# Performance work log

Measured on AMD Instinct MI355X. Metric: run time of the kernel, lower is better.

The kernel has to match this reference:

```python
"""Bidirectional hybrid encoder trunk: DEPTH post-norm (DeepNorm) layers, each with
(1) an adaLN-modulated hybrid token mixer made of parallel head groups, [dilated-mixture
ALiBi attention | bidirectional S5 diagonal state space + GLU], concatenated into one output
projection, and (2) an adaLN-modulated squared-ReLU MLP.

Inputs:  x (BATCH, SEQ, D_MODEL) float32, c (BATCH, D_MODEL) float32 conditioning vector,
         plus per-layer parameters stacked on a leading DEPTH axis.
Output:  (BATCH, SEQ, D_MODEL) float32.
"""
import math
import jax, jax.numpy as jnp
from jax import lax

D_MODEL = 2048
BATCH = 4
SEQ = 8192
DEPTH = 4

ATTN_WIDTH = D_MODEL // 2
HEAD_DIM = 64
N_ATTN_HEADS = ATTN_WIDTH // HEAD_DIM
ATTN_PATTERNS = ((128, 1), (512, 4), (2048, 16))
SSM_WIDTH = D_MODEL - ATTN_WIDTH
SSM_GROUP = 16
SSM_STATE = 64
N_SSM_GROUPS = SSM_WIDTH // SSM_GROUP
IN_WIDTH = 3 * ATTN_WIDTH + SSM_WIDTH
D_FF = 4 * D_MODEL
DEEPNORM_ALPHA = (2 * DEPTH) ** 0.25
DEEPNORM_BETA = (8 * DEPTH) ** -0.25
LN_EPS = 1e-5
NEG_BIG = -1e30
STEP_MIN = 1e-3
STEP_MAX = 1e-1


def _layer_norm(x, g, b):
    xf = x.astype(jnp.float32)
    mu = xf.mean(-1, keepdims=True)
    var = jnp.square(xf - mu).mean(-1, keepdims=True)
    y = (xf - mu) * lax.rsqrt(var + LN_EPS) * g.astype(jnp.float32) + b.astype(jnp.float32)
    return y.astype(x.dtype)


def _rms_norm(x, g):
    xf = x.astype(jnp.float32)
    y = xf * lax.rsqrt(jnp.square(xf).mean(-1, keepdims=True) + LN_EPS) * g.astype(jnp.float32)
    return y.astype(x.dtype)


def _alibi_slopes(n_heads):
    return jnp.exp2(-8.0 * jnp.arange(1, n_heads + 1, dtype=jnp.float32) / n_heads)


def _dilated_band_attention(q, k, v, window, dilation):
    '''One (window, dilation) pattern. q,k,v: (B,H,S,hd). Each query t attends to t + j*dilation,
    |j| <= window/(2*dilation). Keys gathered by stride: the sequence is viewed as dilation residue
    classes of length S/dilation, inside which the pattern is a banded window handled in blocks.
    Returns normalised output (B,H,S,hd) float32 and log softmax denominator (B,H,S).'''
    bsz, nh, seq, hd = q.shape
    half = window // (2 * dilation)
    length = seq // dilation
    nb = -(-length // half)
    lp = nb * half

    def strided(t):
        return t.reshape(bsz, nh, length, dilation, hd).transpose(0, 1, 3, 2, 4)

    qs, ks, vs = strided(q), strided(k), strided(v)
    qb = jnp.pad(qs, ((0, 0), (0, 0), (0, 0), (0, lp - length), (0, 0))).reshape(
        bsz, nh, dilation, nb, half, hd)

    def band(t):
        tp = jnp.pad(t, ((0, 0), (0, 0), (0, 0), (half, lp - length + half), (0, 0))).reshape(
            bsz, nh, dilation, nb + 2, half, hd)
        return jnp.concatenate([tp[:, :, :, 0:nb], tp[:, :, :, 1:nb + 1], tp[:, :, :, 2:nb + 2]], axis=-2)

    kb, vb = band(ks), band(vs)
    q_pos = jnp.arange(nb)[:, None] * half + jnp.arange(half)[None, :]
    k_pos = jnp.arange(nb)[:, None] * half - half + jnp.arange(3 * half)[None, :]
    rel = jnp.abs(k_pos[:, None, :] - q_pos[:, :, None])
    valid = (rel <= half) & (k_pos[:, None, :] >= 0) & (k_pos[:, None, :] < length)
    slopes = _alibi_slopes(nh)
    bias = -slopes[:, None, None, None, None] * (rel * dilation).astype(jnp.float32)

    scores = jnp.einsum('bhrnqd,bhrnkd->bhrnqk', qb, kb).astype(jnp.float32) * (hd ** -0.5) + bias
    scores = jnp.where(valid, scores, NEG_BIG)
    m = scores.max(-1, keepdims=True)
    p = jnp.exp(scores - m)
    den = p.sum(-1)
    out = jnp.einsum('bhrnqk,bhrnkd->bhrnqd', p, vb.astype(jnp.float32)) / den[..., None]
    lse = m[..., 0] + jnp.log(den)
    out = out.reshape(bsz, nh, dilation, lp, hd)[:, :, :, :length].transpose(0, 1, 3, 2, 4)
    lse = lse.reshape(bsz, nh, dilation, lp)[..., :length].transpose(0, 1, 3, 2)
    return out.reshape(bsz, nh, seq, hd), lse.reshape(bsz, nh, seq)


def _dilated_mixture_attention(q, k, v):
    '''LongNet mixture of dilations: per position, pattern outputs weighted by their softmax
    denominators (softmax over the patterns' log-sum-exp). q,k,v: (B,H,S,hd).'''
    outs, lses = [], []
    for window, dilation in ATTN_PATTERNS:
        o, l = _dilated_band_attention(q, k, v, window, dilation)
        outs.append(o)
        lses.append(l)
    w = jax.nn.softmax(jnp.stack(lses), axis=0)
    return jnp.einsum('pbhs,pbhsd->bhsd', w, jnp.stack(outs))


def _complex_affine_combine(e1, e2):
    a1r, a1i, b1r, b1i = e1
    a2r, a2i, b2r, b2i = e2
    return (a1r * a2r - a1i * a2i,
            a1r * a2i + a1i * a2r,
            a2r * b1r - a2i * b1i + b2r,
            a2r * b1i + a2i * b1r + b2i)


def _s5_bidirectional(u, lam_re, lam_im, log_step, b_re, b_im, c_re, c_im, d_skip):
    '''u: (B,S,SSM_WIDTH). Groups of SSM_GROUP channels drive one SSM_STATE complex diagonal state
    (MIMO). Forward and backward scans with separate Lambda/step/B/C, summed, plus D*u.'''
    bsz, seq, _ = u.shape
    f32 = jnp.float32
    ug = u.reshape(bsz, seq, N_SSM_GROUPS, SSM_GROUP).astype(f32)
    y = ug * d_skip.reshape(N_SSM_GROUPS, SSM_GROUP).astype(f32)
    for direction in range(2):
        step = jnp.exp(log_step[direction].astype(f32))[:, None]
        lr, li = lam_re[direction].astype(f32), lam_im[direction].astype(f32)
        mag = jnp.exp(lr * step)
        a_re, a_im = mag * jnp.cos(li * step), mag * jnp.sin(li * step)
        den = lr * lr + li * li
        coef_re = ((a_re - 1.0) * lr + a_im * li) / den
        coef_im = (a_im * lr - (a_re - 1.0) * li) / den
        br, bi = b_re[direction].astype(f32), b_im[direction].astype(f32)
        bb_re = coef_re[..., None] * br - coef_im[..., None] * bi
        bb_im = coef_re[..., None] * bi + coef_im[..., None] * br
        bu_re = jnp.einsum('bsgc,gpc->bsgp', ug, bb_re)
        bu_im = jnp.einsum('bsgc,gpc->bsgp', ug, bb_im)
        shape = bu_re.shape
        elems = (jnp.broadcast_to(a_re, shape), jnp.broadcast_to(a_im, shape), bu_re, bu_im)
        _, _, x_re, x_im = lax.associative_scan(_complex_affine_combine, elems,
                                                reverse=(direction == 1), axis=1)
        y = (y + jnp.einsum('bsgp,gcp->bsgc', x_re, c_re[direction].astype(f32))
             - jnp.einsum('bsgp,gcp->bsgc', x_im, c_im[direction].astype(f32)))
    return y.reshape(bsz, seq, SSM_WIDTH).astype(u.dtype)


def _hybrid_mixer(h, w_in, lam_re, lam_im, log_step, b_re, b_im, c_re, c_im, d_skip,
                  w_glu, b_glu, g_attn, g_ssm, w_out):
    bsz, seq, _ = h.shape
    proj = h @ w_in
    q = proj[..., :ATTN_WIDTH]
    k = proj[..., ATTN_WIDTH:2 * ATTN_WIDTH]
    v = proj[..., 2 * ATTN_WIDTH:3 * ATTN_WIDTH]
    u = proj[..., 3 * ATTN_WIDTH:]

    def heads(t):
        return t.reshape(bsz, seq, N_ATTN_HEADS, HEAD_DIM).transpose(0, 2, 1, 3)

    attn = _dilated_mixture_attention(heads(q), heads(k), heads(v))
    attn = attn.transpose(0, 2, 1, 3).reshape(bsz, seq, ATTN_WIDTH).astype(h.dtype)

    ssm = jax.nn.gelu(_s5_bidirectional(u, lam_re, lam_im, log_step, b_re, b_im, c_re, c_im, d_skip))
    ssm = ssm * jax.nn.sigmoid(ssm @ w_glu + b_glu)

    merged = jnp.concatenate([_rms_norm(attn, g_attn), _rms_norm(ssm, g_ssm)], axis=-1)
    return merged @ w_out


def setup_inputs(seed: int = 0) -> dict:
    key = jax.random.key(seed)
    ks = jax.random.split(key, 24)
    f32 = jnp.float32

    def nrm(k, shape, s):
        return s * jax.random.normal(k, shape, f32)

    lam_shape = (DEPTH, 2, N_SSM_GROUPS, SSM_STATE)
    return {
        'x': nrm(ks[0], (BATCH, SEQ, D_MODEL), 1.0),
        'c': nrm(ks[1], (BATCH, D_MODEL), 1.0),
        'w_ada': nrm(ks[2], (DEPTH, D_MODEL, 6 * D_MODEL), 0.1 * D_MODEL ** -0.5),
        'b_ada': nrm(ks[3], (DEPTH, 6 * D_MODEL), 0.01),
        'w_in': nrm(ks[4], (DEPTH, D_MODEL, IN_WIDTH), D_MODEL ** -0.5),
        'ssm_lam_re': -0.5 * jnp.exp(nrm(ks[5], lam_shape, 0.05)),
        'ssm_lam_im': jnp.pi * jnp.arange(SSM_STATE, dtype=f32) + nrm(ks[6], lam_shape, 0.01),
        'ssm_log_step': jax.random.uniform(ks[7], (DEPTH, 2, N_SSM_GROUPS), f32,
                                           math.log(STEP_MIN), math.log(STEP_MAX)),
        'ssm_b_re': nrm(ks[8], (DEPTH, 2, N_SSM_GROUPS, SSM_STATE, SSM_GROUP), 0.5),
        'ssm_b_im': nrm(ks[9], (DEPTH, 2, N_SSM_GROUPS, SSM_STATE, SSM_GROUP), 0.5),
        'ssm_c_re': nrm(ks[10], (DEPTH, 2, N_SSM_GROUPS, SSM_GROUP, SSM_STATE), (2 * SSM_STATE) ** -0.5),
        'ssm_c_im': nrm(ks[11], (DEPTH, 2, N_SSM_GROUPS, SSM_GROUP, SSM_STATE), (2 * SSM_STATE) ** -0.5),
        'ssm_d': nrm(ks[12], (DEPTH, SSM_WIDTH), 1.0),
        'w_glu': nrm(ks[13], (DEPTH, SSM_WIDTH, SSM_WIDTH), SSM_WIDTH ** -0.5),
        'b_glu': nrm(ks[14], (DEPTH, SSM_WIDTH), 0.01),
        'g_attn': 1.0 + nrm(ks[15], (DEPTH, ATTN_WIDTH), 0.02),
        'g_ssm': 1.0 + nrm(ks[16], (DEPTH, SSM_WIDTH), 0.02),
        'w_out': nrm(ks[17], (DEPTH, D_MODEL, D_MODEL), DEEPNORM_BETA * D_MODEL ** -0.5),
        'ln1_g': 1.0 + nrm(ks[18], (DEPTH, D_MODEL), 0.02),
        'ln1_b': nrm(ks[19], (DEPTH, D_MODEL), 0.02),
        'w_mlp1': nrm(ks[20], (DEPTH, D_MODEL, D_FF), D_MODEL ** -0.5),
        'w_mlp2': nrm(ks[21], (DEPTH, D_FF, D_MODEL), DEEPNORM_BETA * D_FF ** -0.5),
        'ln2_g': 1.0 + nrm(ks[22], (DEPTH, D_MODEL), 0.02),
        'ln2_b': nrm(ks[23], (DEPTH, D_MODEL), 0.02),
    }


def reference(x, c, w_ada, b_ada, w_in, ssm_lam_re, ssm_lam_im, ssm_log_step, ssm_b_re, ssm_b_im,
              ssm_c_re, ssm_c_im, ssm_d, w_glu, b_glu, g_attn, g_ssm, w_out, ln1_g, ln1_b,
              w_mlp1, w_mlp2, ln2_g, ln2_b):
    cond = jax.nn.silu(c)
    for layer in range(DEPTH):
        mods = cond @ w_ada[layer] + b_ada[layer]
        sh1, sc1, g1, sh2, sc2, g2 = jnp.split(mods[:, None, :], 6, axis=-1)
        h = x * (1.0 + sc1) + sh1
        mix = _hybrid_mixer(h, w_in[layer], ssm_lam_re[layer], ssm_lam_im[layer], ssm_log_step[layer],
                            ssm_b_re[layer], ssm_b_im[layer], ssm_c_re[layer], ssm_c_im[layer],
                            ssm_d[layer], w_glu[layer], b_glu[layer], g_attn[layer], g_ssm[layer],
                            w_out[layer])
        x = _layer_norm(DEEPNORM_ALPHA * x + (1.0 + g1) * mix, ln1_g[layer], ln1_b[layer])
        h = x * (1.0 + sc2) + sh2
        ff = jnp.square(jax.nn.relu(h @ w_mlp1[layer])) @ w_mlp2[layer]
        x = _layer_norm(DEEPNORM_ALPHA * x + (1.0 + g2) * ff, ln2_g[layer], ln2_b[layer])
    return x
```

## Files before the change

### kernel.hip

```cpp
#include <hip/hip_runtime.h>
#include <cstdio>
#include <cstdint>
#define GAS __attribute__((address_space(1)))
typedef const __attribute__((address_space(4))) unsigned long long* kargp_t;
__device__ __forceinline__ kargp_t karg() { kargp_t kp = (kargp_t)__builtin_amdgcn_kernarg_segment_ptr(); asm volatile("" : "+s"(kp)); return kp; }
__device__ __forceinline__ const float* IN(int i) { return (const float*)(const GAS float*)karg()[i]; }
__device__ __forceinline__ float* OUTP() { return (float*)(GAS float*)karg()[24]; }
__device__ __forceinline__ unsigned char* WSP() { return (unsigned char*)(GAS unsigned char*)karg()[25]; }
#define WSB(T, off) ((T*)(WSP() + (off)))
__device__ __forceinline__ float fsum_x16x32(float v) {
    { auto r = __builtin_amdgcn_permlane16_swap(__float_as_uint(v), __float_as_uint(v), false, false); v = __uint_as_float(r[0]) + __uint_as_float(r[1]); }
    { auto r = __builtin_amdgcn_permlane32_swap(__float_as_uint(v), __float_as_uint(v), false, false); v = __uint_as_float(r[0]) + __uint_as_float(r[1]); }
    return v;
}
namespace pg8 {
#define PG8_LAS __attribute__((address_space(3)))
typedef unsigned short bf16_t;
typedef short bf16x8 __attribute__((ext_vector_type(8)));
typedef float f32x4 __attribute__((ext_vector_type(4)));
typedef unsigned u32x4 __attribute__((ext_vector_type(4)));
constexpr int BM = 256, BK = 64, HALF = 128, HTB = HALF * BK * 2  , STAGE_BYTES = 8 * HTB, NXCD = 8;

__host__ __device__ __forceinline__ int lds_byte(int r, int c) { const int st = (r >> 4) * 2 + (c >> 5), rr = r & 15, cc = c & 31, ob = rr * 64 + cc * 2; return st * 1024 + (ob ^ (((ob >> 9) & 1) << 5)); }
__host__ __device__ __forceinline__ void stage_rc(int b, int& R, int& C) { const int st = b / 1024, sb = b % 1024, swz = sb ^ (((sb >> 9) & 1) << 5); R = (st >> 1) * 16 + swz / 64; C = (st & 1) * 32 + (swz % 64) / 2; }
__host__ __device__ __forceinline__ int perm32(int rho) { const int n = rho >> 4, i = rho & 15; return 8 * (i >> 2) + 4 * n + (i & 3); }

struct Unit { int pm, pn; };
struct Gemm { const bf16_t* A; const bf16_t* Bt; int K; int ars, aks, ldb; };
__host__ __device__ __forceinline__ Gemm gemm_rm(const bf16_t* A, const bf16_t* Bt, int K) { return Gemm{A, Bt, K, K, 16, K}; }

struct StaticOrder {
    int nM, nN, nwg, G, c, WGM;
    __host__ __device__ void init(int M, int N, int G_, int c_, int wgm = 4) { nM = M / BM; nN = N / BM; nwg = nM * nN; G = G_; c = c_; WGM = wgm; }
    __host__ __device__ bool next(int i, Unit& u) const {
        const long L = (long)i * G + c; if (L >= nwg) return false;
        int wgid = (int)L; { const int q = nwg / NXCD, r = nwg % NXCD, xcd = wgid % NXCD, off = wgid / NXCD; wgid = (xcd < r ? xcd * (q + 1) : r * (q + 1) + (xcd - r) * q) + off; }
        const int nig = WGM * nN, gid = wgid / nig, fm = gid * WGM, gsz = (nM - fm) < WGM ? (nM - fm) : WGM;
        u.pm = fm + ((wgid % nig) % gsz); u.pn = (wgid % nig) / gsz; return true;
    }
    __device__ __forceinline__ void a_ready(const Unit&) const {}
    __device__ __forceinline__ void done(const Unit&) const {}
};

__device__ __forceinline__ unsigned cvt_pk_bf16(float lo, float hi) { unsigned r; asm volatile("v_cvt_pk_bf16_f32 %0, %1, %2" : "=v"(r) : "v"(lo), "v"(hi)); return r; }
typedef float f32x2 __attribute__((ext_vector_type(2)));
template <class E> struct perm2_of { static constexpr bool v = false; };
template <int DPPC> __device__ __forceinline__ u32x4 dpp4(const u32x4& x) { u32x4 r; r.x = (unsigned)__builtin_amdgcn_update_dpp(0, (int)x.x, DPPC, 0xF, 0xF, true); r.y = (unsigned)__builtin_amdgcn_update_dpp(0, (int)x.y, DPPC, 0xF, 0xF, true);
    r.z = (unsigned)__builtin_amdgcn_update_dpp(0, (int)x.z, DPPC, 0xF, 0xF, true); r.w = (unsigned)__builtin_amdgcn_update_dpp(0, (int)x.w, DPPC, 0xF, 0xF, true); return r; }
__device__ __forceinline__ u32x4 sel4(bool c, const u32x4& a, const u32x4& b) { u32x4 r; r.x = c ? a.x : b.x; r.y = c ? a.y : b.y; r.z = c ? a.z : b.z; r.w = c ? a.w : b.w; return r; }
template <int ACT> struct EpiBf16 {
    static constexpr bool PERM = true, AFTER_DRAIN = false; static constexpr bool MIDK = false;
    bf16_t* O; int ldc; int split_cols; size_t split_stride; float scale0;
    __device__ __forceinline__ void operator()(const f32x4 (&acc)[2][2][4][2], const Unit& u, int wr, int wc, int fr, int fq) const {
        const int row0 = u.pm * BM + wr * 64 + fr; int colt = u.pn * BM; bf16_t* base = O;
        float sc = 1.f; if (split_cols) { const int t = colt / split_cols; base += (size_t)t * split_stride; colt -= t * split_cols; if (t == 0) sc = scale0; }
        if constexpr (ACT == 2) {
            const bool even = (fr & 1) == 0;
            const int colA = colt + wc * 64 + 8 * fq + (even ? 0 : 32);
            const long offA = (long)(row0 - (even ? 0 : 1)) * ldc + colA, offB = (long)(row0 + (even ? 1 : 0)) * ldc + colA;
#pragma unroll
            for (int ai = 0; ai < 2; ++ai)
#pragma unroll
                for (int m = 0; m < 4; ++m) { u32x4 w[2];
#pragma unroll
                    for (int bj = 0; bj < 2; ++bj) { f32x4 v0 = acc[ai][bj][m][0], v1 = acc[ai][bj][m][1];
#pragma unroll
                        for (int e = 0; e < 4; ++e) { const float a = fmaxf(v0[e], 0.f), b = fmaxf(v1[e], 0.f); v0[e] = a * a; v1[e] = b * b; }
                        v0 = v0 * sc; v1 = v1 * sc; w[bj].x = cvt_pk_bf16(v0[0], v0[1]); w[bj].y = cvt_pk_bf16(v0[2], v0[3]); w[bj].z = cvt_pk_bf16(v1[0], v1[1]); w[bj].w = cvt_pk_bf16(v1[2], v1[3]); }
                    const u32x4 recv = dpp4<0xB1>(sel4(even, w[1], w[0]));
                    const size_t ro = (size_t)(ai * HALF + m * 16) * ldc;
                    *(u32x4*)(base + offA + ro) = sel4(even, w[0], recv);
                    *(u32x4*)(base + offB + ro) = sel4(even, recv, w[1]); }
        } else {
        const int col0 = colt + wc * 32 + 8 * fq;
#pragma unroll
        for (int ai = 0; ai < 2; ++ai)
#pragma unroll
            for (int m = 0; m < 4; ++m) { bf16_t* rowp = base + (size_t)(row0 + ai * HALF + m * 16) * ldc + col0;
#pragma unroll
                for (int bj = 0; bj < 2; ++bj) { f32x4 v0 = acc[ai][bj][m][0], v1 = acc[ai][bj][m][1];
                    v0 = v0 * sc; v1 = v1 * sc; u32x4 w; w.x = cvt_pk_bf16(v0[0], v0[1]); w.y = cvt_pk_bf16(v0[2], v0[3]); w.z = cvt_pk_bf16(v1[0], v1[1]); w.w = cvt_pk_bf16(v1[2], v1[3]);
                    *(u32x4*)(rowp + bj * HALF) = w; } }
        }
    }
};
template <> struct perm2_of<EpiBf16<2>> { static constexpr bool v = true; };
__device__ __forceinline__ float bf_lo(unsigned w) { return __uint_as_float(w << 16); }
__device__ __forceinline__ float bf_hi(unsigned w) { return __uint_as_float(w & 0xffff0000u); }
typedef _Float16 f16x8 __attribute__((ext_vector_type(8)));
__device__ __forceinline__ u32x4 pack_f16x8(const f32x4& a, const f32x4& b) { f16x8 h = {(_Float16)a[0], (_Float16)a[1], (_Float16)a[2], (_Float16)a[3], (_Float16)b[0], (_Float16)b[1], (_Float16)b[2], (_Float16)b[3]}; return __builtin_bit_cast(u32x4, h); }
__device__ __forceinline__ void unpack_f16x8(const u32x4& w, f32x4& a, f32x4& b) { const f16x8 h = __builtin_bit_cast(f16x8, w); a = (f32x4){(float)h[0], (float)h[1], (float)h[2], (float)h[3]}; b = (f32x4){(float)h[4], (float)h[5], (float)h[6], (float)h[7]}; }
template <bool MIX> struct EpiResidT {
    static constexpr bool PERM = true, AFTER_DRAIN = false; static constexpr bool MIDK = MIX;
    int l, sub;
    size_t mods_off, stats_off, yb_off, ssq_off; int ldc, gstride, rows_per_batch; float alpha;
    size_t cnt_off;
    __device__ __forceinline__ void midk(f32x4 (&acc)[2][2][4][2], const Unit& u, int wr, int wc, int fr, int fq) const {
        const f32x2* rf = (const f32x2*)(WSP() + ssq_off); const int row0 = u.pm * BM + wr * 64 + fr;
        float ratio[8];
#pragma unroll
        for (int i = 0; i < 8; ++i) ratio[i] = rf[row0 + (i >> 2) * HALF + (i & 3) * 16].x;
#pragma unroll
        for (int i = 0; i < 8; ++i)
#pragma unroll
            for (int bj = 0; bj < 2; ++bj)
#pragma unroll
                for (int n = 0; n < 2; ++n) acc[i >> 2][bj][i & 3][n] = acc[i >> 2][bj][i & 3][n] * ratio[i];
    }
    __device__ __forceinline__ void count_in(const Unit& u) const {
        if (threadIdx.x == 0) __hip_atomic_fetch_add((GAS unsigned*)(WSP() + cnt_off) + (l * 2 + sub) * 128 + u.pm, 1u, __ATOMIC_RELAXED, __HIP_MEMORY_SCOPE_AGENT); }
    __device__ __forceinline__ void operator()(const f32x4 (&acc)[2][2][4][2], const Unit& u, int wr, int wc, int fr, int fq) const {
        const int row0 = u.pm * BM + wr * 64 + fr, col0 = u.pn * BM + wc * 32 + 8 * fq;
        const int b = (u.pm * BM) / rows_per_batch;
        const bool first = (l == 0 && sub == 0);
        bf16_t* YB = (bf16_t*)(WSP() + yb_off);
        const float* gate = (const float*)(WSP() + mods_off) + (size_t)l * 4 * gstride + (sub == 0 ? 2 : 5) * ldc;
        const float* stats = (const float*)(WSP() + stats_off);
        const int ll = sub == 0 ? (l > 0 ? l - 1 : 0) : l;
        const float* lg = IN(sub == 0 ? 22 : 18) + (size_t)ll * ldc; const float* lb = IN(sub == 0 ? 23 : 19) + (size_t)ll * ldc;
        f32x4 gv[2][2], gm[2][2], bt[2][2];
#pragma unroll
        for (int bj = 0; bj < 2; ++bj)
#pragma unroll
            for (int n = 0; n < 2; ++n) { gv[bj][n] = *(const f32x4*)(gate + (size_t)b * gstride + col0 + bj * HALF + n * 4) + 1.0f;
                if (!first) { gm[bj][n] = *(const f32x4*)(lg + col0 + bj * HALF + n * 4) * alpha; bt[bj][n] = *(const f32x4*)(lb + col0 + bj * HALF + n * 4) * alpha; }
                else { gm[bj][n] = (f32x4){alpha, alpha, alpha, alpha}; bt[bj][n] = (f32x4){0.f, 0.f, 0.f, 0.f}; } }
        const bf16_t* __restrict__ Yr = YB; bf16_t* __restrict__ Yw = YB;
#pragma unroll
        for (int aq = 0; aq < 4; ++aq) { const int ai = aq >> 1, mb_ = (aq & 1) * 2;
            f32x4 xv[2][2][2]; float mean[2], rstd[2], rsm[2];
            { u32x4 w[2][2];
#pragma unroll
                for (int mm = 0; mm < 2; ++mm) { const int r = row0 + ai * HALF + (mb_ + mm) * 16; const size_t off = (size_t)r * ldc + col0;
                    mean[mm] = 0.f; rstd[mm] = 1.f; if (!first) { const f32x2 st = *(const f32x2*)(stats + 2 * (size_t)r); mean[mm] = st.x; rstd[mm] = st.y; }
                    rsm[mm] = 1.f; if constexpr (MIX) rsm[mm] = ((const f32x2*)(WSP() + ssq_off))[r].y;
#pragma unroll
                    for (int bj = 0; bj < 2; ++bj) w[mm][bj] = *(const u32x4*)(Yr + off + bj * HALF); }
#pragma unroll
                for (int mm = 0; mm < 2; ++mm)
#pragma unroll
                    for (int bj = 0; bj < 2; ++bj) unpack_f16x8(w[mm][bj], xv[mm][bj][0], xv[mm][bj][1]); }
#pragma unroll
            for (int mm = 0; mm < 2; ++mm) { const int m = mb_ + mm; const int r = row0 + ai * HALF + m * 16; const size_t off = (size_t)r * ldc + col0;
#pragma unroll
                for (int bj = 0; bj < 2; ++bj) { f32x4 y[2];
#pragma unroll
                    for (int n = 0; n < 2; ++n) y[n] = ((xv[mm][bj][n] - mean[mm]) * rstd[mm]) * gm[bj][n] + bt[bj][n] + gv[bj][n] * (acc[ai][bj][m][n] * rsm[mm]);
                    { const u32x4 pk_ = pack_f16x8(y[0], y[1]); bf16_t* sp_ = Yw + off + bj * HALF;
                      asm volatile("global_store_dwordx4 %0, %1, off sc1\n\ts_nop 1" :: "v"(sp_), "v"(pk_) : "memory"); } } }
            asm volatile("" ::: "memory"); }
    }
};

template <class E> struct has_cnt { static constexpr bool v = false; };
template <bool MIX> struct has_cnt<EpiResidT<MIX>> { static constexpr bool v = true; };

struct EpiQKVU {
    static constexpr bool PERM = true, AFTER_DRAIN = false; static constexpr bool MIDK = false;
    bf16_t* O; size_t split_stride; float scale0; bf16_t* UX; int nchunk;
    __device__ __forceinline__ void operator()(const f32x4 (&acc)[2][2][4][2], const Unit& u, int wr, int wc, int fr, int fq) const {
        const int row0 = u.pm * BM + wr * 64 + fr; const int t = (u.pn * BM) >> 10; const int colt = (u.pn * BM) & 1023;
        const float sc = (t == 0) ? scale0 : 1.f;
        const int col0 = colt + wc * 32 + 8 * fq;
#pragma unroll
        for (int ai = 0; ai < 2; ++ai)
#pragma unroll
            for (int m = 0; m < 4; ++m) { const int r = row0 + ai * HALF + m * 16;
#pragma unroll
                for (int bj = 0; bj < 2; ++bj) { f32x4 v0 = acc[ai][bj][m][0] * sc, v1 = acc[ai][bj][m][1] * sc;
                    u32x4 w; w.x = cvt_pk_bf16(v0[0], v0[1]); w.y = cvt_pk_bf16(v0[2], v0[3]); w.z = cvt_pk_bf16(v1[0], v1[1]); w.w = cvt_pk_bf16(v1[2], v1[3]);
                    const int col = col0 + bj * HALF;
                    bf16_t* p = (t == 0) ? O + (size_t)r * 1024 + col
                              : (t < 3) ? O + (size_t)t * split_stride + ((size_t)(col >> 6) * (split_stride >> 10) + r) * 64 + (col & 63)
                                        : UX + ((size_t)(col >> 4) * nchunk + (r >> 5)) * 768 + (r & 31) * 16 + (col & 15);
                    *(u32x4*)p = w; } }
    }
};
struct EpiStateF32 {
    static constexpr bool PERM = false, AFTER_DRAIN = false; static constexpr bool MIDK = false;
    float* C;
    __device__ __forceinline__ void operator()(const f32x4 (&acc)[2][2][4][2], const Unit& u, int wr, int wc, int fr, int fq) const {
        const int row0 = u.pm * BM + wr * 64 + fr, col0 = wc * 32 + 4 * fq;
#pragma unroll
        for (int ai = 0; ai < 2; ++ai)
#pragma unroll
            for (int m = 0; m < 4; ++m) { float* rowp = C + (size_t)(row0 + ai * HALF + m * 16) * 256 + col0;
#pragma unroll
                for (int bj = 0; bj < 2; ++bj)
#pragma unroll
                    for (int n = 0; n < 2; ++n) *(f32x4*)(rowp + bj * HALF + n * 16) = acc[ai][bj][m][n]; }
    }
};
__device__ __forceinline__ float gelu_tanh_f(float x) { const float z = 0.7978845608028654f * (x + 0.044715f * x * x * x); return x * __builtin_amdgcn_rcpf(1.f + __expf(-2.f * z)); }
struct EpiSsmY {
    static constexpr bool PERM = true, AFTER_DRAIN = false; static constexpr bool MIDK = false;
    bf16_t* O;
    __device__ __forceinline__ void operator()(const f32x4 (&acc)[2][2][4][2], const Unit& u, int wr, int wc, int fr, int fq) const {
        const int row0 = u.pm * BM + wr * 64 + fr, col0 = (u.pn & 1) * BM + wc * 32 + 8 * fq;
#pragma unroll
        for (int ai = 0; ai < 2; ++ai)
#pragma unroll
            for (int m = 0; m < 4; ++m) { bf16_t* rowp = O + (size_t)(row0 + ai * HALF + m * 16) * 512 + col0;
#pragma unroll
                for (int bj = 0; bj < 2; ++bj) { const f32x4 v0 = acc[ai][bj][m][0], v1 = acc[ai][bj][m][1];
                    u32x4 w; w.x = cvt_pk_bf16(gelu_tanh_f(v0[0]), gelu_tanh_f(v0[1])); w.y = cvt_pk_bf16(gelu_tanh_f(v0[2]), gelu_tanh_f(v0[3]));
                    w.z = cvt_pk_bf16(gelu_tanh_f(v1[0]), gelu_tanh_f(v1[1])); w.w = cvt_pk_bf16(gelu_tanh_f(v1[2]), gelu_tanh_f(v1[3]));
                    *(u32x4*)(rowp + bj * HALF) = w; } }
    }
};
struct EpiGluG {
    static constexpr bool PERM = true, AFTER_DRAIN = false; static constexpr bool MIDK = false;
    const bf16_t* S; size_t gstride; bf16_t* O; int ldo; int ocol; const float* bias; float* ssq;
    __device__ __forceinline__ void operator()(const f32x4 (&acc)[2][2][4][2], const Unit& u, int wr, int wc, int fr, int fq) const {
        const int row0 = u.pm * BM + wr * 64 + fr; const int col0 = u.pn * BM + wc * 32 + 8 * fq;
        f32x4 bv[2][2];
#pragma unroll
        for (int bj = 0; bj < 2; ++bj)
#pragma unroll
            for (int n = 0; n < 2; ++n) bv[bj][n] = *(const f32x4*)(bias + col0 + bj * HALF + 4 * n);
        const bf16_t* __restrict__ Sr = S; bf16_t* __restrict__ Or = O;
#pragma unroll
        for (int ai = 0; ai < 2; ++ai) {
            u32x4 sv[4][2]; float sq[4] = {0.f, 0.f, 0.f, 0.f};
#pragma unroll
            for (int m = 0; m < 4; ++m) { const size_t r = (size_t)(row0 + ai * HALF + m * 16);
#pragma unroll
                for (int bj = 0; bj < 2; ++bj) { const int col = col0 + bj * HALF; sv[m][bj] = *(const u32x4*)(Sr + (size_t)(col >> 4) * gstride + r * 16 + (col & 15)); } }
#pragma unroll
            for (int m = 0; m < 4; ++m) { const size_t r = (size_t)(row0 + ai * HALF + m * 16);
#pragma unroll
                for (int bj = 0; bj < 2; ++bj) { const f32x4 z0 = acc[ai][bj][m][0] + bv[bj][0], z1 = acc[ai][bj][m][1] + bv[bj][1];
                    const int col = col0 + bj * HALF; const u32x4 w_ = sv[m][bj];
                    float s[8] = {bf_lo(w_.x), bf_hi(w_.x), bf_lo(w_.y), bf_hi(w_.y), bf_lo(w_.z), bf_hi(w_.z), bf_lo(w_.w), bf_hi(w_.w)};
                    float o[8];
#pragma unroll
                    for (int e = 0; e < 4; ++e) { o[e] = s[e] * __builtin_amdgcn_rcpf(1.f + __expf(-z0[e])); o[4 + e] = s[4 + e] * __builtin_amdgcn_rcpf(1.f + __expf(-z1[e])); }
                    u32x4 w; w.x = cvt_pk_bf16(o[0], o[1]); w.y = cvt_pk_bf16(o[2], o[3]); w.z = cvt_pk_bf16(o[4], o[5]); w.w = cvt_pk_bf16(o[6], o[7]);
#pragma unroll
// ... 85 lines not shown
            if constexpr (SP2) {
            PG8_LDB(B0, 0, 0); PG8_LDB(B1, 0, 1); PG8_SCHED; PG8_LDA(At, 0, 0); PG8_STAGE(PG8_SA(1, 1), a1 + hstepA, voffA);
            PG8_WAIT_V(8); PG8_WAIT_L(0); PG8_BAR; PG8_MMA(0, 0, At, B0); PG8_MMA(0, 1, At, B1); PG8_BAR; PG8_SCHED;
            PG8_LDA(At, 0, 1); PG8_STAGE(PG8_SB(0, 0), b2, voffB); PG8_STAGE(PG8_SB(0, 1), b2 + hstepB, voffB); PG8_STAGE(PG8_SA(0, 0), a2, voffA);
            PG8_WAIT_V(8); PG8_WAIT_L(0); PG8_BAR; PG8_MMA(1, 0, At, B0); PG8_MMA(1, 1, At, B1); PG8_BAR; PG8_SCHED;
            PG8_LDB(B0, 1, 0); PG8_LDB(B1, 1, 1); PG8_SCHED; PG8_LDA(At, 1, 0); PG8_STAGE(PG8_SA(0, 1), a2 + hstepA, voffA);
            PG8_WAIT_V(8); PG8_WAIT_L(0); PG8_BAR; PG8_MMA(0, 0, At, B0); PG8_MMA(0, 1, At, B1); PG8_BAR; PG8_SCHED;
            PG8_LDA(At, 1, 1); PG8_STAGE(PG8_SB(1, 0), b3, voffB); PG8_STAGE(PG8_SB(1, 1), b3 + hstepB, voffB); PG8_STAGE(PG8_SA(1, 0), a3, voffA);
            PG8_WAIT_V(8); PG8_WAIT_L(0); PG8_BAR; PG8_MMA(1, 0, At, B0); PG8_MMA(1, 1, At, B1); PG8_BAR; PG8_SCHED;
            } else {
            PG8_LDB(B0, 0, 0); PG8_SCHED; PG8_LDA(At, 0, 0); PG8_STAGE(PG8_SA(1, 1), a1 + hstepA, voffA);
            PG8_WAIT_L(8); PG8_BAR; PG8_WAIT_L(0); PG8_MMA(0, 0, At, B0); PG8_BAR; PG8_SCHED;
            PG8_LDB(B1, 0, 1); PG8_STAGE(PG8_SB(0, 0), b2, voffB);
            PG8_BAR; PG8_WAIT_L(0); PG8_MMA(0, 1, At, B1); PG8_BAR;
            PG8_LDA(At, 0, 1); PG8_STAGE(PG8_SA(0, 0), a2, voffA);
            PG8_BAR; PG8_WAIT_L(0); PG8_MMA(1, 0, At, B0); PG8_BAR; PG8_SCHED;
            PG8_STAGE(PG8_SB(0, 1), b2 + hstepB, voffB);
            PG8_WAIT_V(6); PG8_BAR; PG8_MMA(1, 1, At, B1); PG8_BAR;
            PG8_LDB(B0, 1, 0); PG8_SCHED; PG8_LDA(At, 1, 0); PG8_STAGE(PG8_SA(0, 1), a2 + hstepA, voffA);
            PG8_WAIT_L(8); PG8_BAR; PG8_WAIT_L(0); PG8_MMA(0, 0, At, B0); PG8_BAR; PG8_SCHED;
            PG8_LDB(B1, 1, 1); PG8_STAGE(PG8_SB(1, 0), b3, voffB);
            PG8_BAR; PG8_WAIT_L(0); PG8_MMA(0, 1, At, B1); PG8_BAR;
            PG8_LDA(At, 1, 1); PG8_STAGE(PG8_SA(1, 0), a3, voffA);
            PG8_BAR; PG8_WAIT_L(0); PG8_MMA(1, 0, At, B0); PG8_BAR; PG8_SCHED;
            PG8_STAGE(PG8_SB(1, 1), b3 + hstepB, voffB);
            PG8_WAIT_V(6); PG8_BAR; PG8_MMA(1, 1, At, B1); PG8_BAR;
            }
        }
        if constexpr (Epi::MIDK) { if (kh == 0) E.midk(acc, cur, wr, wc, fr, fq); }
        }
        if constexpr (ALIGN_EPI) { if (wr == 0) PG8_BAR; }
        if constexpr (has_cnt<Epi>::v) { if (ui > 0) E.count_in(prv); prv = cur; }
        if constexpr (!Epi::AFTER_DRAIN) { E(acc, cur, wr, wc, fr, fq); S.done(cur); }
        if (!has_next) break;
        cur = nxt; cA = nA; cB = nB; ++ui;
        if constexpr (ALIGN_EPI) { if (wr == 1) PG8_BAR; }
    }
    PG8_WAIT_V(0);
    if constexpr (!ALIGN_EPI) { if (wr == 0) PG8_BAR; }
    PG8_BAR;
    if constexpr (has_cnt<Epi>::v) E.count_in(cur);
    static_assert(!Epi::AFTER_DRAIN, "after-drain epilogues are not supported by this body");
#undef PG8_SA
#undef PG8_SB
#undef PG8_STAGE
#undef PG8_LDA
#undef PG8_LDB
#undef PG8_MMA
#undef PG8_WAIT_V
#undef PG8_WAIT_L
#undef PG8_BAR
#undef PG8_SCHED
}
}
constexpr int NWAVES = 8;
constexpr int BATCH = 4, SEQ = 8192, DM = 2048, DEPTH = 4;
constexpr int M = BATCH * SEQ;
constexpr int AW = 1024, NH = 16, HD = 64;
constexpr int SW = 1024, SG = 16, SP = 64, NG = 64;
constexpr int INW = 4096, FF = 8192, NMOD = 6 * DM;
constexpr float LN_EPS = 1e-5f;
constexpr float ALPHA = 1.681792830507429f;

constexpr size_t MiB = 1u << 20;
constexpr size_t WS_CTL = 0, CTL_ZERO_BYTES = 1 * MiB;
constexpr size_t WS_RF = 512 * 1024;
constexpr size_t WS_MODS = 1 * MiB;
constexpr size_t WS_STATS = 1 * MiB + 768 * 1024;
constexpr size_t WS_WIN = 2 * MiB;
constexpr size_t WS_WGLU = WS_WIN + 64 * MiB;
constexpr size_t WS_WOUT = WS_WGLU + 8 * MiB;
constexpr size_t WS_W1 = WS_WOUT + 32 * MiB;
constexpr size_t WS_W2 = WS_W1 + 128 * MiB;
constexpr size_t WS_H = WS_W2 + 128 * MiB;
constexpr size_t WS_YB = WS_H + 128 * MiB;
constexpr size_t WS_MRG = WS_YB + 128 * MiB;
constexpr size_t WS_BIG = WS_MRG + 128 * MiB;
constexpr size_t WS_QKV = WS_BIG, WS_UX = WS_BIG + 192 * MiB, WS_S = WS_BIG + 288 * MiB, WS_YACT = WS_BIG + 352 * MiB  , WS_HID = WS_BIG;
constexpr size_t WS_BST = WS_BIG + 512 * MiB;
constexpr size_t WS_WY = WS_BST + 64 * MiB;
constexpr size_t WS_SSQP = WS_WY + 192 * MiB;
constexpr size_t WS_END = WS_SSQP + 4 * MiB;
constexpr size_t WS_LNCNT = 768 * 1024, WS_LNQ = 768 * 1024 + 8192;
constexpr int CW_BAR = 4096;

constexpr int RING_OFF = 0, RING_BYTES = 131072;
constexpr int LDS_BYTES = 163840;
constexpr int LDSCTL_OFF = LDS_BYTES - 1024, MISC_OFF = LDSCTL_OFF + 320;

#define LAS __attribute__((address_space(3)))
typedef unsigned short bf16;
typedef unsigned v4u __attribute__((ext_vector_type(4)));
typedef float f32x4 __attribute__((ext_vector_type(4)));
typedef short bf16x8 __attribute__((ext_vector_type(8)));
typedef GAS unsigned gu32;
typedef GAS unsigned long long gu64;
#define RLX_AGENT __ATOMIC_RELAXED, __HIP_MEMORY_SCOPE_AGENT
#define LDS_WAIT() asm volatile("s_waitcnt lgkmcnt(0)" ::: "memory")
__device__ __forceinline__ unsigned f2bf(float f) { unsigned u = __builtin_bit_cast(unsigned, f); return (u + 0x7fffu + ((u >> 16) & 1u)) >> 16; }
__device__ __forceinline__ unsigned pk2(float lo, float hi) { return f2bf(lo) | (f2bf(hi) << 16); }

#define XB_TMO      128
#define XB_XCNT(j)  (256  + 64 * (j))
#define XB_XSUB(j)  (1280 + 64 * (j))
#define XB_XGEN(j)  (2304 + 64 * (j))
#define XB_TOP      3328
#define XB_TOPGEN   3392
#define XCD_BAR_WORDS 3456
#define XB_SPIN_CAP (1u << 18)

__device__ __forceinline__ unsigned xb_ld(unsigned* p)              { return __hip_atomic_load(p, __ATOMIC_RELAXED, __HIP_MEMORY_SCOPE_AGENT); }
__device__ __forceinline__ unsigned xb_add(unsigned* p, unsigned v) { return __hip_atomic_fetch_add(p, v, __ATOMIC_RELAXED, __HIP_MEMORY_SCOPE_AGENT); }
__device__ __forceinline__ unsigned xb_xcc_id() { return (unsigned)__builtin_amdgcn_s_getreg((3 << 11) | 20) & 0xFu; }
#define XB_SPIN(cond, bar) do { unsigned _sp = 0; while (cond) { __builtin_amdgcn_s_sleep(1); \
    if ((++_sp & 255u) == 0u) { if (xb_ld(&(bar)[XB_TMO])) break; if (_sp > XB_SPIN_CAP) { atomicAdd(&(bar)[XB_TMO], 1u); break; } } } } while (0)

struct XcdBarrier {
    unsigned* bar; unsigned x;
    volatile LAS unsigned* st;
};

__device__ __forceinline__ XcdBarrier xcd_barrier_post(unsigned* bar, volatile LAS unsigned* st) {
    XcdBarrier b; b.bar = bar; b.x = xb_xcc_id(); b.st = st;
    if (threadIdx.x == 0) (void)xb_add(&bar[XB_XCNT(b.x)], 1u);
    return b;
}
__device__ __forceinline__ void xcd_barrier_complete(unsigned* bar, unsigned x, unsigned& nloc, unsigned& nx) {
    const unsigned G = gridDim.x * gridDim.y * gridDim.z;
    unsigned sum, cnt, mine, sp = 0u;
    for (;;) {
        sum = 0u; cnt = 0u; mine = 0u;
#pragma unroll
        for (unsigned j = 0; j < 16; ++j) { const unsigned c = xb_ld(&bar[XB_XCNT(j)]); sum += c; cnt += (c > 0u) ? 1u : 0u; mine = (j == x) ? c : mine; }
        if (sum == G) break;
        __builtin_amdgcn_s_sleep(1);
        if ((++sp & 255u) == 0u) { if (xb_ld(&bar[XB_TMO])) break; if (sp > XB_SPIN_CAP) { atomicAdd(&bar[XB_TMO], 1u); break; } }
    }
    nloc = mine > 0u ? mine : 1u; nx = cnt > 0u ? cnt : 1u;
}

__device__ __forceinline__ void xcd_barrier(const XcdBarrier& b) {
    asm volatile("s_waitcnt vmcnt(0)" ::: "memory");
    __syncthreads();
    if (threadIdx.x == 0) {
        unsigned* bar = b.bar;
        __builtin_amdgcn_s_waitcnt(0);
        unsigned nloc = b.st[0], nx = b.st[1];
        if (nloc == 0u) { xcd_barrier_complete(bar, b.x, nloc, nx); b.st[0] = nloc; b.st[1] = nx; }
        const unsigned old = xb_add(&bar[XB_XSUB(b.x)], 1u);
        const unsigned gen = old / nloc;
        if (old + 1u == (gen + 1u) * nloc) {
            __builtin_amdgcn_fence(__ATOMIC_RELEASE, "agent");
            asm volatile("s_waitcnt vmcnt(0)" ::: "memory");
            const unsigned og = xb_add(&bar[XB_TOP], 1u);
            const unsigned tg = og / nx;
            if (og + 1u == (tg + 1u) * nx) xb_add(&bar[XB_TOPGEN], 1u);
            else XB_SPIN(xb_ld(&bar[XB_TOPGEN]) == tg, bar);
            __builtin_amdgcn_fence(__ATOMIC_ACQUIRE, "agent");
            xb_add(&bar[XB_XGEN(b.x)], 1u);
            asm volatile("s_waitcnt vmcnt(0)" ::: "memory");
        } else {
            XB_SPIN(xb_ld(&bar[XB_XGEN(b.x)]) == gen, bar);
            __builtin_amdgcn_fence(__ATOMIC_ACQUIRE, "agent");
            asm volatile("s_waitcnt vmcnt(0)" ::: "memory");
        }
    }
// ... 410 lines not shown
    }
    __syncthreads();
    {   bf16* W = WY + (size_t)g * 512 * KX; const float* Dk = IN(12) + (size_t)l * SW + g * SG;
#pragma unroll 1
        for (int v = tid; v < 512 * 96; v += NWAVES * 64) { const int n = v / 96, kv = v % 96, i = n >> 4, co = n & 15, k0 = 8 * kv;
            float val[8];
            if (k0 < 512) { const int j = k0 >> 4, ci0 = k0 & 15;
                if (j < i) {
#pragma unroll
                    for (int e = 0; e < 8; ++e) val[e] = KT[(0 * 32 + (i - j)) * 256 + co * 16 + ci0 + e];
                } else if (j > i) {
#pragma unroll
                    for (int e = 0; e < 8; ++e) val[e] = KT[(1 * 32 + (j - i)) * 256 + co * 16 + ci0 + e];
                } else { const float dsk = Dk[co];
#pragma unroll
                    for (int e = 0; e < 8; ++e) val[e] = KT[co * 16 + ci0 + e] + KT[32 * 256 + co * 16 + ci0 + e] + ((ci0 + e == co) ? dsk : 0.f); }
            } else { const int q = k0 - 512, dir = q >> 7, comp = (q >> 6) & 1, p0 = q & 63; const int e_ = dir == 0 ? i + 1 : 32 - i;
#pragma unroll
                for (int e = 0; e < 8; ++e) { const f32x2v z = cmul(CC[(dir * 16 + co) * 64 + p0 + e], PW[(dir * 32 + e_ - 1) * 64 + p0 + e]); val[e] = comp == 0 ? z.x : -z.y; } }
            v4u o; o.x = pk2(val[0], val[1]); o.y = pk2(val[2], val[3]); o.z = pk2(val[4], val[5]); o.w = pk2(val[6], val[7]);
            *(v4u*)(W + (size_t)n * KX + k0) = o; }
    }
    {   bf16* B = BST + (size_t)g * 256 * 512;
#pragma unroll 1
        for (int v = tid; v < 256 * 64; v += NWAVES * 64) { const int n = v >> 6, kv = v & 63, dir = n >> 7, comp = (n >> 6) & 1, p = n & 63, j = kv >> 1, ci0 = (kv & 1) * 8;
            const int e_ = dir == 0 ? 31 - j : j; const f32x2v pw = PWR_(dir, e_, p);
            float val[8];
#pragma unroll
            for (int e = 0; e < 8; ++e) { const f32x2v z = cmul(pw, BB[(dir * 64 + p) * 16 + ci0 + e]); val[e] = comp == 0 ? z.x : z.y; }
            v4u o; o.x = pk2(val[0], val[1]); o.y = pk2(val[2], val[3]); o.z = pk2(val[4], val[5]); o.w = pk2(val[6], val[7]);
            *(v4u*)(B + (size_t)n * 512 + 8 * kv) = o; }
    }
#undef PWR_
    __syncthreads();
}
__device__ __forceinline__ void ssm_scan_coop(int l, const float* S  , bf16* UX  , LAS unsigned char* lds, int vcu, int G, int wave) {
    const int lane = opaque_tid() & 63;
    const int seg = wave & 3, slot = wave >> 2;
    LAS float* T = (LAS float*)lds;
    for (int it0 = vcu; it0 < NG * BATCH * 2; it0 += 2 * G) {
        const int it = it0 + slot * G; const bool act = it < NG * BATCH * 2;
        const int itc = act ? it : it0;
        const int dir = itc & 1, b = (itc >> 1) & 3, g = itc >> 3;
        const size_t gi = ((size_t)l * 2 + dir) * NG + g;
        const float step = __expf(IN(7)[gi]); const float lr = IN(5)[gi * SP + lane], li = IN(6)[gi * SP + lane];
        float sn, cs; const float mag = __expf(lr * step * (float)CH); sincosf(li * step * (float)CH, &sn, &cs);
        const float ar = mag * cs, ai = mag * sn;
        const float magS = __expf(lr * step * (float)(CH * 64)); float snS, csS; sincosf(li * step * (float)(CH * 64), &snS, &csS);
        const float Ar = magS * csS, Ai = magS * snS;
        const size_t row0 = (size_t)g * NCHUNK + (size_t)b * CPS;
        const float* Sp = S + row0 * 256 + dir * 128 + lane; bf16* Xp = UX + row0 * KX + 512 + dir * 128 + lane;
        float sr[64], si[64];
#pragma unroll
        for (int k = 0; k < 64; ++k) { const int cc = 64 * seg + k, c = dir ? (CPS - 1 - cc) : cc; sr[k] = Sp[(size_t)c * 256]; si[k] = Sp[(size_t)c * 256 + 64]; }
        float er = 0.f, ei = 0.f;
#pragma unroll
        for (int k = 0; k < 64; ++k) { const float nr = ar * er - ai * ei + sr[k], ni = ar * ei + ai * er + si[k]; er = nr; ei = ni; }
        T[((slot * 4 + seg) * 2 + 0) * 64 + lane] = er; T[((slot * 4 + seg) * 2 + 1) * 64 + lane] = ei;
        __syncthreads();
        er = 0.f; ei = 0.f;
        for (int q = 0; q < seg; ++q) { const float tr = T[((slot * 4 + q) * 2 + 0) * 64 + lane], ti = T[((slot * 4 + q) * 2 + 1) * 64 + lane];
            const float nr = Ar * er - Ai * ei + tr, ni = Ar * ei + Ai * er + ti; er = nr; ei = ni; }
        if (act) {
#pragma unroll
            for (int k = 0; k < 64; ++k) { const int cc = 64 * seg + k, c = dir ? (CPS - 1 - cc) : cc;
                Xp[(size_t)c * KX] = (bf16)f2bf(er); Xp[(size_t)c * KX + 64] = (bf16)f2bf(ei);
                const float nr = ar * er - ai * ei + sr[k], ni = ar * ei + ai * er + si[k]; er = nr; ei = ni; } }
        __syncthreads();
    }
}

__global__ void __launch_bounds__(NWAVES * 64, 2) mega_fwd(Ptrs P_unused) {
    extern __shared__ __attribute__((aligned(16))) unsigned char lds_raw[];
    LAS unsigned char* lds = (LAS unsigned char*)lds_raw;
    const int tid = threadIdx.x, wave = __builtin_amdgcn_readfirstlane(tid >> 6);
    const int G = gridDim.x;
    const int vcu = (G % 8 == 0) ? ((int)blockIdx.x % 8) * (G / 8) + (int)blockIdx.x / 8 : (int)blockIdx.x;
    const int gw = vcu * NWAVES + wave, ngw = G * NWAVES;
    for (int u = tid; u < (LDS_BYTES - LDSCTL_OFF) / 4; u += NWAVES * 64) ((LAS unsigned*)(lds + LDSCTL_OFF))[u] = 0u;
    __syncthreads();
    (void)xcd_barrier_post(WSB(unsigned, WS_CTL) + CW_BAR, (volatile LAS unsigned*)(lds + MISC_OFF) + 8);
#define GRID_BAR() do { XcdBarrier b_; b_.bar = WSB(unsigned, WS_CTL) + CW_BAR; b_.x = xb_xcc_id(); b_.st = (volatile LAS unsigned*)(lds + MISC_OFF) + 8; xcd_barrier(b_); } while (0)

    p0_mods(lds, wave);
    __syncthreads();
    p0_weights(lds, gw, ngw, wave);
    __syncthreads();
    for (int it = vcu; it < DEPTH * NG; it += G) ssm_prep_item(it / NG, it % NG, lds, WSB(bf16, WS_BST) + (size_t)(it / NG) * NG * 256 * 512, WSB(bf16, WS_WY) + (size_t)(it / NG) * NG * 512 * KX);
    GRID_BAR();
    row_mod_pass(IN(0), WSB(bf16, WS_H), WSB(bf16, WS_YB), WSB(float, WS_MODS), 0 * DM, 1 * DM, gw, ngw);
    GRID_BAR();

#pragma unroll 1
    for (int l = 0; l < DEPTH; ++l) {
        { pg8::Gemm g = pg8::gemm_rm(WSB(bf16, WS_H), WSB(bf16, WS_WIN) + (size_t)l * INW * DM, DM); pg8::StaticOrder S; S.init(M, INW, G, (int)blockIdx.x);
          pg8::EpiQKVU E{WSB(bf16, WS_QKV), (size_t)M * AW, at3::QSCALE, WSB(bf16, WS_UX), NCHUNK};
          pg8::gemm_phase<pg8::EpiQKVU, pg8::StaticOrder, true, true>(lds + RING_OFF, g, S, E); }
        GRID_BAR();
        { pg8::Gemm g{WSB(bf16, WS_UX), WSB(bf16, WS_BST) + (size_t)l * NG * 256 * 512, 512, KX, 16, 512}; pg8::GroupOrder S; S.init(NG, 4, 1, G, vcu);
          pg8::EpiStateF32 E{WSB(float, WS_S)};
          pg8::gemm_phase<pg8::EpiStateF32, pg8::GroupOrder, true, true>(lds + RING_OFF, g, S, E); }
        GRID_BAR();
        ssm_scan_coop(l, WSB(float, WS_S), WSB(bf16, WS_UX), lds + RING_OFF, vcu, G, wave);
        __syncthreads();
        at3::attn_phase(WSB(bf16, WS_QKV), WSB(bf16, WS_QKV) + (size_t)M * AW, WSB(bf16, WS_QKV) + (size_t)2 * M * AW, WSB(bf16, WS_MRG), WSB(float, WS_SSQP), lds + RING_OFF, vcu, G, wave);
        GRID_BAR();
        { pg8::Gemm g{WSB(bf16, WS_UX), WSB(bf16, WS_WY) + (size_t)l * NG * 512 * KX, KX, KX, 16, KX}; pg8::GroupOrder S; S.init(NG, 4, 2, G, vcu);
          pg8::EpiSsmY E{WSB(bf16, WS_YACT)};
          pg8::gemm_phase<pg8::EpiSsmY, pg8::GroupOrder, true, true>(lds + RING_OFF, g, S, E); }
        GRID_BAR();
        { pg8::Gemm g{WSB(bf16, WS_YACT), WSB(bf16, WS_WGLU) + (size_t)l * SW * SW, SW, 16, M * 16, SW}; pg8::StaticOrder S; S.init(M, SW, G, (int)blockIdx.x);
          pg8::EpiGluG E{WSB(bf16, WS_YACT), (size_t)M * 16, WSB(bf16, WS_MRG), DM, AW, IN(14) + (size_t)l * SW, WSB(float, WS_SSQP) + (size_t)M * 16};
          pg8::gemm_phase<pg8::EpiGluG, pg8::StaticOrder, true, true>(lds + RING_OFF, g, S, E); }
        GRID_BAR();
        row_factor_pass(WSB(float, WS_SSQP), WSB(float, WS_RF), vcu * NWAVES * 64, G * NWAVES * 64);
        GRID_BAR();
        { pg8::Gemm g = pg8::gemm_rm(WSB(bf16, WS_MRG), WSB(bf16, WS_WOUT) + (size_t)l * DM * DM, DM); pg8::StaticOrder S; S.init(M, DM, G, (int)blockIdx.x);
          pg8::EpiResidT<true> E{l, 0, WS_MODS, WS_STATS, WS_YB, WS_RF, DM, NMOD, SEQ, ALPHA, WS_LNCNT};
          pg8::gemm_phase<pg8::EpiResidT<true>, pg8::StaticOrder, true, true>(lds + RING_OFF, g, S, E); }
        ln_queue_pass(lds, l * 2, WSB(bf16, WS_YB), WSB(bf16, WS_H), nullptr, WSB(float, WS_STATS), IN(18) + (size_t)l * DM, IN(19) + (size_t)l * DM, WSB(float, WS_MODS) + (size_t)l * BATCH * NMOD, 3 * DM, 4 * DM, G);
        GRID_BAR();
        { pg8::Gemm g = pg8::gemm_rm(WSB(bf16, WS_H), WSB(bf16, WS_W1) + (size_t)l * FF * DM, DM); pg8::StaticOrder S; S.init(M, FF, G, (int)blockIdx.x);
          pg8::EpiBf16<2> E{WSB(bf16, WS_HID), FF, 0, 0, 1.f};
          pg8::gemm_phase<pg8::EpiBf16<2>, pg8::StaticOrder, true, true>(lds + RING_OFF, g, S, E); }
        GRID_BAR();
        { pg8::Gemm g = pg8::gemm_rm(WSB(bf16, WS_HID), WSB(bf16, WS_W2) + (size_t)l * DM * FF, FF); pg8::StaticOrder S; S.init(M, DM, G, (int)blockIdx.x);
          pg8::EpiResidT<false> E{l, 1, WS_MODS, WS_STATS, WS_YB, WS_RF, DM, NMOD, SEQ, ALPHA, WS_LNCNT};
          pg8::gemm_phase<pg8::EpiResidT<false>, pg8::StaticOrder, true, true>(lds + RING_OFF, g, S, E); }
        ln_queue_pass(lds, l * 2 + 1, WSB(bf16, WS_YB), WSB(bf16, WS_H), (l + 1 == DEPTH) ? OUTP() : nullptr, WSB(float, WS_STATS), IN(22) + (size_t)l * DM, IN(23) + (size_t)l * DM, (l + 1 < DEPTH) ? WSB(float, WS_MODS) + (size_t)(l + 1) * BATCH * NMOD : nullptr, 0 * DM, 1 * DM, G);
        if (l + 1 < DEPTH) GRID_BAR();
    }
}

extern "C" void kernel_launch(void* const* d_in, const int* in_sizes, int n_in, void* d_out, int out_size, void* d_ws, size_t ws_size, hipStream_t stream) {
    static int grid = 0;
    if (grid == 0) {
        if (n_in != 24 || out_size != M * DM || ws_size < WS_END) { fprintf(stderr, "kernel_launch: unexpected shapes (n_in %d out %d ws %zu)\n", n_in, out_size, ws_size); grid = -1; return; }
        int dev = 0, cus = 0, per_cu = 0;
        if (hipGetDevice(&dev) != hipSuccess || hipDeviceGetAttribute(&cus, hipDeviceAttributeMultiprocessorCount, dev) != hipSuccess) { grid = -1; return; }
        if (hipFuncSetAttribute((const void*)mega_fwd, hipFuncAttributeMaxDynamicSharedMemorySize, LDS_BYTES) != hipSuccess) { fprintf(stderr, "kernel_launch: hipFuncSetAttribute failed\n"); grid = -1; return; }
        if (hipOccupancyMaxActiveBlocksPerMultiprocessor(&per_cu, (const void*)mega_fwd, NWAVES * 64, LDS_BYTES) != hipSuccess || per_cu < 1)
            fprintf(stderr, "kernel_launch: note: occupancy query reports %d workgroups per CU\n", per_cu);
        (void)hipGetLastError();
        grid = cus;
    }
    if (grid < 0) return;
    if (hipMemsetAsync((char*)d_ws + WS_CTL, 0, CTL_ZERO_BYTES, stream) != hipSuccess) return;
    Ptrs p{};
    for (int i = 0; i < 24; ++i) p.in[i] = (const float*)d_in[i];
    p.out = (float*)d_out; p.ws = (unsigned char*)d_ws;
    hipLaunchKernelGGL(mega_fwd, dim3(grid), dim3(NWAVES * 64), LDS_BYTES, stream, p);
}
```

Measured before the change: 12.44 ms.

## Replace grid barrier between MLP GEMMs with per-row-block readiness counters

The MLP up-projection epilogue now bumps a per-row-block atomic counter, and the down-projection waits on that counter for its row block instead of a full grid barrier. This lets FF2 tiles start as soon as their input rows are complete, overlapping the tail of FF1 with the start of FF2. A startup check of XCD ids decides whether the barrier can be skipped, with a fallback to the barrier otherwise. Spin-waiting adds atomic polling traffic and a risk of stalls. The counters are not visibly reset between calls, which could break correctness on repeated launches.

After: 12.42 ms (median of 3 runs). No clear change (-0.1%).

```diff
diff --git a/kernel.hip b/kernel.hip
--- a/kernel.hip
+++ b/kernel.hip
@@ -42,15 +42,24 @@
     __device__ __forceinline__ void done(const Unit&) const {}
 };
 
+struct StaticOrderDep : StaticOrder {
+    size_t cnt_off; unsigned need;
+    __device__ __forceinline__ void a_ready(const Unit& u) const {
+        const __attribute__((address_space(1))) unsigned* c = (const __attribute__((address_space(1))) unsigned*)(WSP() + cnt_off) + u.pm;
+        for (unsigned spins = 0; (unsigned)__builtin_amdgcn_readfirstlane(__hip_atomic_load(c, __ATOMIC_RELAXED, __HIP_MEMORY_SCOPE_AGENT)) != need && spins < (1u << 24); ++spins) __builtin_amdgcn_s_sleep(4);
+    }
+};
 __device__ __forceinline__ unsigned cvt_pk_bf16(float lo, float hi) { unsigned r; asm volatile("v_cvt_pk_bf16_f32 %0, %1, %2" : "=v"(r) : "v"(lo), "v"(hi)); return r; }
 typedef float f32x2 __attribute__((ext_vector_type(2)));
 template <class E> struct perm2_of { static constexpr bool v = false; };
 template <int DPPC> __device__ __forceinline__ u32x4 dpp4(const u32x4& x) { u32x4 r; r.x = (unsigned)__builtin_amdgcn_update_dpp(0, (int)x.x, DPPC, 0xF, 0xF, true); r.y = (unsigned)__builtin_amdgcn_update_dpp(0, (int)x.y, DPPC, 0xF, 0xF, true);
     r.z = (unsigned)__builtin_amdgcn_update_dpp(0, (int)x.z, DPPC, 0xF, 0xF, true); r.w = (unsigned)__builtin_amdgcn_update_dpp(0, (int)x.w, DPPC, 0xF, 0xF, true); return r; }
 __device__ __forceinline__ u32x4 sel4(bool c, const u32x4& a, const u32x4& b) { u32x4 r; r.x = c ? a.x : b.x; r.y = c ? a.y : b.y; r.z = c ? a.z : b.z; r.w = c ? a.w : b.w; return r; }
-template <int ACT> struct EpiBf16 {
+template <int ACT, bool CNT = false> struct EpiBf16 {
     static constexpr bool PERM = true, AFTER_DRAIN = false; static constexpr bool MIDK = false;
-    bf16_t* O; int ldc; int split_cols; size_t split_stride; float scale0;
+    bf16_t* O; int ldc; int split_cols; size_t split_stride; float scale0; size_t cnt_off = 0;
+    __device__ __forceinline__ void count_in(const Unit& u) const {
+        if (threadIdx.x == 0) __hip_atomic_fetch_add((GAS unsigned*)(WSP() + cnt_off) + u.pm, 1u, __ATOMIC_RELAXED, __HIP_MEMORY_SCOPE_AGENT); }
     __device__ __forceinline__ void operator()(const f32x4 (&acc)[2][2][4][2], const Unit& u, int wr, int wc, int fr, int fq) const {
         const int row0 = u.pm * BM + wr * 64 + fr; int colt = u.pn * BM; bf16_t* base = O;
         float sc = 1.f; if (split_cols) { const int t = colt / split_cols; base += (size_t)t * split_stride; colt -= t * split_cols; if (t == 0) sc = scale0; }
@@ -84,7 +93,7 @@
         }
     }
 };
-template <> struct perm2_of<EpiBf16<2>> { static constexpr bool v = true; };
+template <bool CNT> struct perm2_of<EpiBf16<2, CNT>> { static constexpr bool v = true; };
 __device__ __forceinline__ float bf_lo(unsigned w) { return __uint_as_float(w << 16); }
 __device__ __forceinline__ float bf_hi(unsigned w) { return __uint_as_float(w & 0xffff0000u); }
 typedef _Float16 f16x8 __attribute__((ext_vector_type(8)));
@@ -154,6 +163,7 @@
 
 template <class E> struct has_cnt { static constexpr bool v = false; };
 template <bool MIX> struct has_cnt<EpiResidT<MIX>> { static constexpr bool v = true; };
+template <int ACT> struct has_cnt<EpiBf16<ACT, true>> { static constexpr bool v = true; };
 
 struct EpiQKVU {
     static constexpr bool PERM = true, AFTER_DRAIN = false; static constexpr bool MIDK = false;
@@ -405,6 +415,8 @@
 constexpr size_t WS_SSQP = WS_WY + 192 * MiB;
 constexpr size_t WS_END = WS_SSQP + 4 * MiB;
 constexpr size_t WS_LNCNT = 768 * 1024, WS_LNQ = 768 * 1024 + 8192;
+constexpr size_t WS_HIDCNT = 768 * 1024 + 16384;
+constexpr size_t WS_XCHK = 768 * 1024 + 24576;
 constexpr int CW_BAR = 4096;
 
 constexpr int RING_OFF = 0, RING_BYTES = 131072;
@@ -981,12 +993,18 @@
     (void)xcd_barrier_post(WSB(unsigned, WS_CTL) + CW_BAR, (volatile LAS unsigned*)(lds + MISC_OFF) + 8);
 #define GRID_BAR() do { XcdBarrier b_; b_.bar = WSB(unsigned, WS_CTL) + CW_BAR; b_.x = xb_xcc_id(); b_.st = (volatile LAS unsigned*)(lds + MISC_OFF) + 8; xcd_barrier(b_); } while (0)
 
+    if (tid == 0) { typedef GAS unsigned gu32_; gu32_* xc = (gu32_*)(WSP() + WS_XCHK) + 2 * ((int)blockIdx.x % 8); const unsigned id = xb_xcc_id();
+        __hip_atomic_fetch_max(xc, id + 1u, __ATOMIC_RELAXED, __HIP_MEMORY_SCOPE_AGENT); __hip_atomic_fetch_max(xc + 1, 16u - id, __ATOMIC_RELAXED, __HIP_MEMORY_SCOPE_AGENT); }
     p0_mods(lds, wave);
     __syncthreads();
     p0_weights(lds, gw, ngw, wave);
     __syncthreads();
     for (int it = vcu; it < DEPTH * NG; it += G) ssm_prep_item(it / NG, it % NG, lds, WSB(bf16, WS_BST) + (size_t)(it / NG) * NG * 256 * 512, WSB(bf16, WS_WY) + (size_t)(it / NG) * NG * 512 * KX);
     GRID_BAR();
+    if (tid == 0) { typedef GAS unsigned gu32_; const gu32_* xc = (const gu32_*)(WSP() + WS_XCHK); unsigned ok = (G % 8 == 0) ? 1u : 0u;
+        for (int r = 0; r < 8; ++r) ok &= (__hip_atomic_load(xc + 2 * r, __ATOMIC_RELAXED, __HIP_MEMORY_SCOPE_AGENT) + __hip_atomic_load(xc + 2 * r + 1, __ATOMIC_RELAXED, __HIP_MEMORY_SCOPE_AGENT) == 17u) ? 1u : 0u;
+        ((volatile LAS unsigned*)(lds + LDSCTL_OFF + 996))[0] = ok; }
+    __syncthreads();
     row_mod_pass(IN(0), WSB(bf16, WS_H), WSB(bf16, WS_YB), WSB(float, WS_MODS), 0 * DM, 1 * DM, gw, ngw);
     GRID_BAR();
 
@@ -1020,12 +1038,12 @@
         ln_queue_pass(lds, l * 2, WSB(bf16, WS_YB), WSB(bf16, WS_H), nullptr, WSB(float, WS_STATS), IN(18) + (size_t)l * DM, IN(19) + (size_t)l * DM, WSB(float, WS_MODS) + (size_t)l * BATCH * NMOD, 3 * DM, 4 * DM, G);
         GRID_BAR();
         { pg8::Gemm g = pg8::gemm_rm(WSB(bf16, WS_H), WSB(bf16, WS_W1) + (size_t)l * FF * DM, DM); pg8::StaticOrder S; S.init(M, FF, G, (int)blockIdx.x);
-          pg8::EpiBf16<2> E{WSB(bf16, WS_HID), FF, 0, 0, 1.f};
-          pg8::gemm_phase<pg8::EpiBf16<2>, pg8::StaticOrder, true, true>(lds + RING_OFF, g, S, E); }
-        GRID_BAR();
-        { pg8::Gemm g = pg8::gemm_rm(WSB(bf16, WS_HID), WSB(bf16, WS_W2) + (size_t)l * DM * FF, FF); pg8::StaticOrder S; S.init(M, DM, G, (int)blockIdx.x);
+          pg8::EpiBf16<2, true> E{WSB(bf16, WS_HID), FF, 0, 0, 1.f, WS_HIDCNT + (size_t)l * 512};
+          pg8::gemm_phase<pg8::EpiBf16<2, true>, pg8::StaticOrder, true, true>(lds + RING_OFF, g, S, E); }
+        if (((volatile LAS unsigned*)(lds + LDSCTL_OFF + 996))[0] == 0u) GRID_BAR();
+        { pg8::Gemm g = pg8::gemm_rm(WSB(bf16, WS_HID), WSB(bf16, WS_W2) + (size_t)l * DM * FF, FF); pg8::StaticOrderDep S; S.init(M, DM, G, (int)blockIdx.x); S.cnt_off = WS_HIDCNT + (size_t)l * 512; S.need = FF / 256;
           pg8::EpiResidT<false> E{l, 1, WS_MODS, WS_STATS, WS_YB, WS_RF, DM, NMOD, SEQ, ALPHA, WS_LNCNT};
-          pg8::gemm_phase<pg8::EpiResidT<false>, pg8::StaticOrder, true, true>(lds + RING_OFF, g, S, E); }
+          pg8::gemm_phase<pg8::EpiResidT<false>, pg8::StaticOrderDep, true, true>(lds + RING_OFF, g, S, E); }
         ln_queue_pass(lds, l * 2 + 1, WSB(bf16, WS_YB), WSB(bf16, WS_H), (l + 1 == DEPTH) ? OUTP() : nullptr, WSB(float, WS_STATS), IN(22) + (size_t)l * DM, IN(23) + (size_t)l * DM, (l + 1 < DEPTH) ? WSB(float, WS_MODS) + (size_t)(l + 1) * BATCH * NMOD : nullptr, 0 * DM, 1 * DM, G);
         if (l + 1 < DEPTH) GRID_BAR();
     }
```
